# Kernel tuning notes

Hardware: AMD Instinct MI355X
Metric: run time of the kernel (lower is better)

The kernel has to match this reference:

```python
"""One layer of a chunk-causal hybrid streaming-encoder trunk (Griffin-style gated parallel merge).

Inputs:
  x : (BATCH, SEQ, D_MODEL) float32 residual stream
  p : (DEPTH, BATCH, SEQ, PLE_DIM) float32 per-layer input embeddings
  learned parameters stacked over DEPTH (see setup_inputs)
Output:
  (BATCH, SEQ, D_MODEL) float32

Per layer:
  u = RMSNorm(h); z = u @ W_in (single combined projection, columns partitioned into
  SWA q/k/v, FoX q/k/v, FoX forget-gate logits, two per-channel branch gates)
  branch A: sliding-window GQA (window 128 = 2 chunks, block-causal chunk mask) with ALiBi
            and learned per-head attention sinks, computed in banded 128-query blocks
  branch B: forgetting attention (FoX): logits + cumsum(log f) decay bias, per-frame causal,
            swept over 128-query blocks
  each branch projected to D_MODEL, merged by sigmoid gates, one output projection, residual add
  squared-ReLU MLP (pre-RMSNorm), residual add
  per-layer embedding: h += sigmoid(RMSNorm(h) @ W_g) * (p[i] @ W_p)
Final RMSNorm.
"""
import jax, jax.numpy as jnp
from jax import lax
import numpy as np

D_MODEL = 1024
BATCH = 2
SEQ = 8192
DEPTH = 1

CHUNK = 64
PLE_DIM = 256
HEAD_DIM = 64
SWA_HEADS = 8
SWA_KV_HEADS = 2
SWA_GROUP = SWA_HEADS // SWA_KV_HEADS
WINDOW = 128
SWA_BLOCK = WINDOW
FOX_HEADS = 8
FOX_BLOCK = 128
D_FF = 4 * D_MODEL
N_BRANCH = 2
RMS_EPS = 1e-6

SWA_Q = SWA_HEADS * HEAD_DIM
SWA_KV = SWA_KV_HEADS * HEAD_DIM
FOX_W = FOX_HEADS * HEAD_DIM
GATE_W = N_BRANCH * D_MODEL
SPLIT_POINTS = tuple(np.cumsum([SWA_Q, SWA_KV, SWA_KV, FOX_W, FOX_W, FOX_W, FOX_HEADS]).tolist())
D_IN = SPLIT_POINTS[-1] + GATE_W


def alibi_slopes(n_heads):
    return jnp.asarray(np.array([2.0 ** (-8.0 * (h + 1) / n_heads) for h in range(n_heads)], dtype=np.float32))


def rms_norm(x, g):
    x32 = x.astype(jnp.float32)
    y = x32 * lax.rsqrt(jnp.mean(jnp.square(x32), axis=-1, keepdims=True) + RMS_EPS)
    return (y * g.astype(jnp.float32)).astype(x.dtype)


def sliding_window_attention(q, k, v, sinks):
    """q: (B,S,SWA_HEADS,hd); k,v: (B,S,SWA_KV_HEADS,hd); sinks: (SWA_HEADS,). Returns (B,S,SWA_Q)."""
    B, S = q.shape[0], q.shape[1]
    nb = S // SWA_BLOCK
    SB = SWA_BLOCK
    qb = q.reshape(B, nb, SB, SWA_KV_HEADS, SWA_GROUP, HEAD_DIM)
    kb = k.reshape(B, nb, SB, SWA_KV_HEADS, HEAD_DIM)
    vb = v.reshape(B, nb, SB, SWA_KV_HEADS, HEAD_DIM)

    def band(t):
        prev = jnp.pad(t[:, :-1], ((0, 0), (1, 0), (0, 0), (0, 0), (0, 0)))
        return jnp.concatenate([prev, t], axis=2)

    k_band, v_band = band(kb), band(vb)
    s = jnp.einsum('bnqkgd,bnskd->bnkgqs', qb, k_band).astype(jnp.float32) * (HEAD_DIM ** -0.5)

    qi = jnp.arange(SB)[:, None] + SB
    si = jnp.arange(2 * SB)[None, :]
    chunk_diff = qi // CHUNK - si // CHUNK
    band_ok = (chunk_diff >= 0) & (chunk_diff <= WINDOW // CHUNK)
    real_key = (jnp.arange(nb)[:, None, None] > 0) | (si >= SB)[None]
    mask = band_ok[None] & real_key

    slopes = alibi_slopes(SWA_HEADS).reshape(SWA_KV_HEADS, SWA_GROUP)
    alibi = -slopes[:, :, None, None] * jnp.abs(qi - si).astype(jnp.float32)
    s = jnp.where(mask[None, :, None, None], s + alibi[None, None], -jnp.inf)

    sink = jnp.broadcast_to(sinks.astype(jnp.float32).reshape(SWA_KV_HEADS, SWA_GROUP)[None, None, :, :, None, None],
                            s.shape[:-1] + (1,))
    probs = jax.nn.softmax(jnp.concatenate([s, sink], axis=-1), axis=-1)[..., :-1]
    out = jnp.einsum('bnkgqs,bnskd->bnqkgd', probs.astype(v.dtype), v_band)
    return out.reshape(B, S, SWA_Q)


def forgetting_attention(q, k, v, f_logit):
    """FoX: q,k,v (B,S,FOX_HEADS,hd); f_logit (B,S,FOX_HEADS). Per-frame causal. Returns (B,S,FOX_W)."""
    B, S = q.shape[0], q.shape[1]
    nb = S // FOX_BLOCK
    log_f = jax.nn.log_sigmoid(f_logit.astype(jnp.float32))
    c = jnp.cumsum(log_f, axis=1)
    c_k = c.transpose(0, 2, 1)
    kh = k.transpose(0, 2, 1, 3)
    vh = v.transpose(0, 2, 1, 3)
    q_blocks = q.reshape(B, nb, FOX_BLOCK, FOX_HEADS, HEAD_DIM).transpose(1, 0, 3, 2, 4)
    c_blocks = c.reshape(B, nb, FOX_BLOCK, FOX_HEADS).transpose(1, 0, 3, 2)
    k_pos = jnp.arange(S)
    scale = HEAD_DIM ** -0.5

    def one_block(args):
        qb, cq, n = args
        s = jnp.einsum('bhqd,bhsd->bhqs', qb, kh).astype(jnp.float32) * scale
        s = s + cq[..., None] - c_k[:, :, None, :]
        q_pos = n * FOX_BLOCK + jnp.arange(FOX_BLOCK)
        s = jnp.where((k_pos[None, :] <= q_pos[:, None])[None, None], s, -jnp.inf)
        probs = jax.nn.softmax(s, axis=-1)
        return jnp.einsum('bhqs,bhsd->bhqd', probs.astype(vh.dtype), vh)

    out = lax.map(one_block, (q_blocks, c_blocks, jnp.arange(nb, dtype=jnp.int32)))
    return out.transpose(1, 0, 3, 2, 4).reshape(B, S, FOX_W)


def setup_inputs(seed: int = 0) -> dict:
    key = jax.random.key(seed)
    ks = jax.random.split(key, 18)

    def dense(k, fan_in, fan_out):
        return jax.random.normal(k, (DEPTH, fan_in, fan_out), jnp.float32) * fan_in ** -0.5

    def gain(k, shape):
        return 1.0 + 0.02 * jax.random.normal(k, shape, jnp.float32)

    return {
        "x": jax.random.normal(ks[0], (BATCH, SEQ, D_MODEL), jnp.float32),
        "p": jax.random.normal(ks[1], (DEPTH, BATCH, SEQ, PLE_DIM), jnp.float32),
        "g_mix": gain(ks[2], (DEPTH, D_MODEL)),
        "w_in": dense(ks[3], D_MODEL, D_IN),
        "b_forget": 3.0 + 0.5 * jax.random.normal(ks[4], (DEPTH, FOX_HEADS), jnp.float32),
        "swa_sinks": 0.5 * jax.random.normal(ks[5], (DEPTH, SWA_HEADS), jnp.float32),
        "w_br_swa": dense(ks[6], SWA_Q, D_MODEL),
        "w_br_fox": dense(ks[7], FOX_W, D_MODEL),
        "w_mix_out": dense(ks[8], D_MODEL, D_MODEL),
        "g_mlp": gain(ks[9], (DEPTH, D_MODEL)),
        "w_ff1": dense(ks[10], D_MODEL, D_FF),
        "w_ff2": dense(ks[11], D_FF, D_MODEL),
        "g_ple": gain(ks[12], (DEPTH, D_MODEL)),
        "w_ple_gate": dense(ks[13], D_MODEL, D_MODEL),
        "w_ple_proj": dense(ks[14], PLE_DIM, D_MODEL),
        "g_final": gain(ks[15], (D_MODEL,)),
    }


def reference(x, p, g_mix, w_in, b_forget, swa_sinks, w_br_swa, w_br_fox, w_mix_out,
              g_mlp, w_ff1, w_ff2, g_ple, w_ple_gate, w_ple_proj, g_final):
    B, S = x.shape[0], x.shape[1]
    h = x
    for i in range(DEPTH):
        u = rms_norm(h, g_mix[i])
        z = u @ w_in[i]
        q_a, k_a, v_a, q_b, k_b, v_b, f_b, gate_logits = jnp.split(z, SPLIT_POINTS, axis=-1)
        y_a = sliding_window_attention(
            q_a.reshape(B, S, SWA_HEADS, HEAD_DIM),
            k_a.reshape(B, S, SWA_KV_HEADS, HEAD_DIM),
            v_a.reshape(B, S, SWA_KV_HEADS, HEAD_DIM),
            swa_sinks[i]) @ w_br_swa[i]
        y_b = forgetting_attention(
            q_b.reshape(B, S, FOX_HEADS, HEAD_DIM),
            k_b.reshape(B, S, FOX_HEADS, HEAD_DIM),
            v_b.reshape(B, S, FOX_HEADS, HEAD_DIM),
            f_b + b_forget[i]) @ w_br_fox[i]
        gates = jax.nn.sigmoid(gate_logits).reshape(B, S, N_BRANCH, D_MODEL)
        mixed = gates[:, :, 0] * y_a + gates[:, :, 1] * y_b
        h = h + mixed @ w_mix_out[i]
        u = rms_norm(h, g_mlp[i])
        h = h + jnp.square(jax.nn.relu(u @ w_ff1[i])) @ w_ff2[i]
        ple_gate = jax.nn.sigmoid(rms_norm(h, g_ple[i]) @ w_ple_gate[i])
        h = h + ple_gate * (p[i] @ w_ple_proj[i])
    return rms_norm(h, g_final)
```

## Files before the change

kernel.hip:

```cpp
#include <hip/hip_runtime.h>
#include <hip/hip_cooperative_groups.h>
#include <cstdio>
#include <cstdint>
__device__ __forceinline__ int fresh_lane() { int l; asm volatile("v_mbcnt_lo_u32_b32 %0, -1, 0\n\tv_mbcnt_hi_u32_b32 %0, -1, %0" : "=v"(l)); return l; }

namespace pg8 {

#define PG8_LAS __attribute__((address_space(3)))
typedef unsigned short bf16_t;
typedef short bf16x8 __attribute__((ext_vector_type(8)));
typedef float f32x4 __attribute__((ext_vector_type(4)));
typedef unsigned u32x4 __attribute__((ext_vector_type(4)));
constexpr int BM = 256, BK = 64, HALF = 128, HTB = HALF * BK * 2  , STAGE_BYTES = 8 * HTB, NXCD = 8, WGM = 8;

__host__ __device__ __forceinline__ int lds_byte(int r, int c) { const int st = (r >> 4) * 2 + (c >> 5), rr = r & 15, cc = c & 31, ob = rr * 64 + cc * 2; return st * 1024 + (ob ^ (((ob >> 9) & 1) << 5)); }
__host__ __device__ __forceinline__ void stage_rc(int b, int& R, int& C) { const int st = b / 1024, sb = b % 1024, swz = sb ^ (((sb >> 9) & 1) << 5); R = (st >> 1) * 16 + swz / 64; C = (st & 1) * 32 + (swz % 64) / 2; }
__host__ __device__ __forceinline__ int perm32(int rho) { const int n = rho >> 4, i = rho & 15; return 8 * (i >> 2) + 4 * n + (i & 3); }

struct Unit { int pm, pn; };
struct Gemm { const bf16_t* A; const bf16_t* Bt; int M, N, K, lda; };

struct StaticOrder {
    int nM, nN, nwg, G, c;
    __host__ __device__ void init(int M, int N, int G_, int c_) { nM = M / BM; nN = N / BM; nwg = nM * nN; G = G_; c = c_; }
    __host__ __device__ bool next(int i, Unit& u) const {
        const long L = (long)i * G + c; if (L >= nwg) return false;
        int wgid = (int)L; { const int q = nwg / NXCD, r = nwg % NXCD, xcd = wgid % NXCD, off = wgid / NXCD; wgid = (xcd < r ? xcd * (q + 1) : r * (q + 1) + (xcd - r) * q) + off; }
        const int nig = WGM * nN, gid = wgid / nig, fm = gid * WGM, gsz = (nM - fm) < WGM ? (nM - fm) : WGM;
        u.pm = fm + ((wgid % nig) % gsz); u.pn = (wgid % nig) / gsz; return true;
    }
    __device__ __forceinline__ void a_ready(const Unit&) const {}
    __device__ __forceinline__ void done(const Unit&) const {}
};

__device__ __forceinline__ unsigned cvt_pk_bf16(float lo, float hi) { unsigned r; asm volatile("v_cvt_pk_bf16_f32 %0, %1, %2" : "=v"(r) : "v"(lo), "v"(hi)); return r; }
typedef float f32x2 __attribute__((ext_vector_type(2)));
struct OneUnit { int pm, pn; __device__ bool next(int i, Unit& u) const { if (i) return false; u.pm = pm; u.pn = pn; return true; } __device__ __forceinline__ void a_ready(const Unit&) const {} __device__ __forceinline__ void done(const Unit&) const {} };
constexpr int ZP = 4352;
constexpr float C2F = 0.125f * 1.4426950408889634f;
__device__ __forceinline__ float sigmoidf_fast(float x) { return __builtin_amdgcn_rcpf(1.0f + __builtin_amdgcn_exp2f(-1.4426950408889634f * x)); }
__device__ __forceinline__ f32x4 bf4_lo(unsigned a, unsigned b) { return (f32x4){__uint_as_float(a << 16), __uint_as_float(a & 0xffff0000u), __uint_as_float(b << 16), __uint_as_float(b & 0xffff0000u)}; }
__device__ __forceinline__ u32x4 pack8(f32x4 v0, f32x4 v1) { u32x4 w; w.x = cvt_pk_bf16(v0[0], v0[1]); w.y = cvt_pk_bf16(v0[2], v0[3]); w.z = cvt_pk_bf16(v1[0], v1[1]); w.w = cvt_pk_bf16(v1[2], v1[3]); return w; }
__device__ __forceinline__ float rstd_from_stats(const float* st, int row) { const f32x4* s = (const f32x4*)(st + (size_t)row * 16); const f32x4 a = s[0], b = s[1], c = s[2], d = s[3];
    const float t = ((a[0] + a[1]) + (a[2] + a[3])) + ((b[0] + b[1]) + (b[2] + b[3])) + ((c[0] + c[1]) + (c[2] + c[3])) + ((d[0] + d[1]) + (d[2] + d[3])); return 1.0f / sqrtf(t * (1.0f / 1024.0f) + 1e-6f); }
#define EPI_ROWS(...) _Pragma("unroll") for (int ai = 0; ai < 2; ++ai) _Pragma("unroll") for (int m = 0; m < 4; ++m) { const int row = u.pm * BM + ai * HALF + wr * 64 + m * 16 + fr; __VA_ARGS__ asm volatile("" ::: "memory"); }
#define EPI_COLS(...) _Pragma("unroll") for (int bj = 0; bj < 2; ++bj) { const int col = u.pn * BM + bj * HALF + wc * 32 + 8 * fq; const f32x4 a0 = acc[ai][bj][m][0], a1 = acc[ai][bj][m][1]; __VA_ARGS__ }
struct EpiZ { static constexpr bool PERM = true, AFTER_DRAIN = false; bf16_t* Z; unsigned* NM; int pn_off;
    __device__ __forceinline__ void operator()(const f32x4 (&acc)[2][2][4][2], const Unit& u, int wr, int wc, int fr, int fq) const {
        const int pn = u.pn + pn_off; const int mode = (pn >= 9) ? 2 : ((pn == 0 || pn == 1 || pn == 3 || pn == 4) ? 1 : 0);
        const bool nrm = (pn >= 3 && pn <= 6); float mx0 = 0.f, mx1 = 0.f;
        EPI_ROWS( bf16_t* rowp = Z + (size_t)row * ZP; EPI_COLS( f32x4 v0 = a0, v1 = a1;
            if (mode == 1) { v0 = v0 * C2F; v1 = v1 * C2F; }
            else if (mode == 2) { _Pragma("unroll") for (int e = 0; e < 4; ++e) { v0[e] = sigmoidf_fast(v0[e]); v1[e] = sigmoidf_fast(v1[e]); } }
            if (nrm) { float ss = ((v0[0] * v0[0] + v0[1] * v0[1]) + (v0[2] * v0[2] + v0[3] * v0[3])) + ((v1[0] * v1[0] + v1[1] * v1[1]) + (v1[2] * v1[2] + v1[3] * v1[3]));
                ss += __shfl_xor(ss, 16); ss += __shfl_xor(ss, 32); if (bj == 0) mx0 = fmaxf(mx0, ss); else mx1 = fmaxf(mx1, ss); }
            *(u32x4*)(rowp + col + pn_off * BM) = pack8(v0, v1); ) )
        if (nrm) {
#pragma unroll
            for (int o = 1; o < 16; o <<= 1) { mx0 = fmaxf(mx0, __shfl_xor(mx0, o)); mx1 = fmaxf(mx1, __shfl_xor(mx1, o)); }
            if (fr == 0 && fq == 0) {
                const int isk = (pn >= 5), cr = (pn - (isk ? 5 : 3)) * 4 + (wc >> 1), half = wc & 1;
                unsigned* b0 = isk ? NM + 1024 + ((u.pm >> 5) * 8 + cr) * 2 + half : NM + (u.pm * 8 + cr) * 2 + half;
                atomicMax(b0, __float_as_uint(mx0 * 1.0001f)); atomicMax(b0 + 4, __float_as_uint(mx1 * 1.0001f));
            } }
    } };
#define EPI_GROUP(NR, ...) _Pragma("unroll") for (int ai = 0; ai < 2; ++ai) _Pragma("unroll") for (int mg = 0; mg < 4; mg += NR) { __VA_ARGS__ asm volatile("" ::: "memory"); }
#define EPI_ROWOF(mm) (u.pm * BM + ai * HALF + wr * 64 + (mm) * 16 + fr)
#define EPI_COLOF(bj) (u.pn * BM + (bj) * HALF + wc * 32 + 8 * fq)
struct EpiT1 { static constexpr bool PERM = true, AFTER_DRAIN = false; const bf16_t* G; bf16_t* T;
    __device__ __forceinline__ void operator()(const f32x4 (&acc)[2][2][4][2], const Unit& u, int wr, int wc, int fr, int fq) const {
        EPI_GROUP(4, u32x4 g[4][2];
            _Pragma("unroll") for (int i = 0; i < 4; ++i) _Pragma("unroll") for (int bj = 0; bj < 2; ++bj) g[i][bj] = *(const u32x4*)(G + (size_t)EPI_ROWOF(mg + i) * ZP + EPI_COLOF(bj));
            _Pragma("unroll") for (int i = 0; i < 4; ++i) _Pragma("unroll") for (int bj = 0; bj < 2; ++bj)
                *(u32x4*)(T + (size_t)EPI_ROWOF(mg + i) * 1024 + EPI_COLOF(bj)) = pack8(acc[ai][bj][mg + i][0] * bf4_lo(g[i][bj].x, g[i][bj].y), acc[ai][bj][mg + i][1] * bf4_lo(g[i][bj].z, g[i][bj].w)); )
    } };
struct EpiMix { static constexpr bool PERM = true, AFTER_DRAIN = false; const bf16_t* G; const bf16_t* T; bf16_t* O;
    __device__ __forceinline__ void operator()(const f32x4 (&acc)[2][2][4][2], const Unit& u, int wr, int wc, int fr, int fq) const {
        EPI_GROUP(4, u32x4 g[4][2]; u32x4 t[4][2];
            _Pragma("unroll") for (int i = 0; i < 4; ++i) _Pragma("unroll") for (int bj = 0; bj < 2; ++bj) { g[i][bj] = *(const u32x4*)(G + (size_t)EPI_ROWOF(mg + i) * ZP + EPI_COLOF(bj));
                t[i][bj] = *(const u32x4*)(T + (size_t)EPI_ROWOF(mg + i) * 1024 + EPI_COLOF(bj)); }
            _Pragma("unroll") for (int i = 0; i < 4; ++i) _Pragma("unroll") for (int bj = 0; bj < 2; ++bj) {
                const f32x4 v0 = bf4_lo(t[i][bj].x, t[i][bj].y) + acc[ai][bj][mg + i][0] * bf4_lo(g[i][bj].x, g[i][bj].y), v1 = bf4_lo(t[i][bj].z, t[i][bj].w) + acc[ai][bj][mg + i][1] * bf4_lo(g[i][bj].z, g[i][bj].w);
                *(u32x4*)(O + (size_t)EPI_ROWOF(mg + i) * 1024 + EPI_COLOF(bj)) = pack8(v0, v1); } )
    } };
template <bool BASE_BF16> struct EpiRes { static constexpr bool PERM = true, AFTER_DRAIN = false; const void* base; bf16_t* hb; float* st;
    __device__ __forceinline__ void operator()(const f32x4 (&acc)[2][2][4][2], const Unit& u, int wr, int wc, int fr, int fq) const {
        EPI_GROUP(4, f32x4 b[4][2][2];
            _Pragma("unroll") for (int i = 0; i < 4; ++i) _Pragma("unroll") for (int bj = 0; bj < 2; ++bj) { const size_t off = (size_t)EPI_ROWOF(mg + i) * 1024 + EPI_COLOF(bj);
                if constexpr (BASE_BF16) { const u32x4 r = *(const u32x4*)((const bf16_t*)base + off); b[i][bj][0] = bf4_lo(r.x, r.y); b[i][bj][1] = bf4_lo(r.z, r.w); }
                else { const float* bp = (const float*)base + off; b[i][bj][0] = *(const f32x4*)bp; b[i][bj][1] = *(const f32x4*)(bp + 4); } }
            _Pragma("unroll") for (int i = 0; i < 4; ++i) { float ss = 0.f; const int row = EPI_ROWOF(mg + i);
                _Pragma("unroll") for (int bj = 0; bj < 2; ++bj) { const size_t off = (size_t)row * 1024 + EPI_COLOF(bj); const f32x4 h0 = b[i][bj][0] + acc[ai][bj][mg + i][0], h1 = b[i][bj][1] + acc[ai][bj][mg + i][1];
                    *(u32x4*)(hb + off) = pack8(h0, h1);
                    ss += ((h0[0] * h0[0] + h0[1] * h0[1]) + (h0[2] * h0[2] + h0[3] * h0[3])) + ((h1[0] * h1[0] + h1[1] * h1[1]) + (h1[2] * h1[2] + h1[3] * h1[3])); }
                ss += __shfl_xor(ss, 16); ss += __shfl_xor(ss, 32); if (fq == 0) st[(size_t)row * 16 + u.pn * 4 + wc] = ss; } )
    } };
struct EpiRelu2 { static constexpr bool PERM = true, AFTER_DRAIN = false; const float* st; bf16_t* O;
    __device__ __forceinline__ void operator()(const f32x4 (&acc)[2][2][4][2], const Unit& u, int wr, int wc, int fr, int fq) const {
        float rsv[2][4];
        _Pragma("unroll") for (int ai = 0; ai < 2; ++ai) { _Pragma("unroll") for (int m = 0; m < 4; ++m) rsv[ai][m] = rstd_from_stats(st, u.pm * BM + ai * HALF + wr * 64 + m * 16 + fr);
            asm volatile("" : "+v"(rsv[ai][0]), "+v"(rsv[ai][1]), "+v"(rsv[ai][2]), "+v"(rsv[ai][3]) :: "memory"); }
        EPI_ROWS( const float rs = rsv[ai][m]; EPI_COLS( f32x4 v0 = a0 * rs, v1 = a1 * rs;
            _Pragma("unroll") for (int e = 0; e < 4; ++e) { const float x0 = fmaxf(v0[e], 0.f), x1 = fmaxf(v1[e], 0.f); v0[e] = x0 * x0; v1[e] = x1 * x1; }
            *(u32x4*)(O + (size_t)row * 4096 + col) = pack8(v0, v1); ) )
    } };
struct EpiPP { static constexpr bool PERM = true, AFTER_DRAIN = false; bf16_t* T;
    __device__ __forceinline__ void operator()(const f32x4 (&acc)[2][2][4][2], const Unit& u, int wr, int wc, int fr, int fq) const {
        EPI_ROWS( EPI_COLS( *(u32x4*)(T + (size_t)row * 1024 + col) = pack8(a0, a1); ) )
    } };
struct EpiPle { static constexpr bool PERM = true, AFTER_DRAIN = false; const float* st_in; const bf16_t* T; const bf16_t* hsrc; float* out; float* st;
    __device__ __forceinline__ void operator()(const f32x4 (&acc)[2][2][4][2], const Unit& u, int wr, int wc, int fr, int fq) const {
        float rsv[2][4];
        _Pragma("unroll") for (int ai = 0; ai < 2; ++ai) { _Pragma("unroll") for (int m = 0; m < 4; ++m) rsv[ai][m] = rstd_from_stats(st_in, u.pm * BM + ai * HALF + wr * 64 + m * 16 + fr);
            asm volatile("" : "+v"(rsv[ai][0]), "+v"(rsv[ai][1]), "+v"(rsv[ai][2]), "+v"(rsv[ai][3]) :: "memory"); }
        EPI_GROUP(2, u32x4 hv[2][2]; u32x4 tv[2][2];
            _Pragma("unroll") for (int i = 0; i < 2; ++i) _Pragma("unroll") for (int bj = 0; bj < 2; ++bj) { const size_t off = (size_t)EPI_ROWOF(mg + i) * 1024 + EPI_COLOF(bj);
                    hv[i][bj] = *(const u32x4*)(hsrc + off); tv[i][bj] = *(const u32x4*)(T + off); }
            _Pragma("unroll") for (int i = 0; i < 2; ++i) { float ss = 0.f; const int row = EPI_ROWOF(mg + i); const float rs = rsv[ai][mg + i];
                _Pragma("unroll") for (int bj = 0; bj < 2; ++bj) { const size_t off = (size_t)row * 1024 + EPI_COLOF(bj);
                    f32x4 g0 = acc[ai][bj][mg + i][0] * rs, g1 = acc[ai][bj][mg + i][1] * rs; _Pragma("unroll") for (int e = 0; e < 4; ++e) { g0[e] = sigmoidf_fast(g0[e]); g1[e] = sigmoidf_fast(g1[e]); }
                    const f32x4 h0 = bf4_lo(hv[i][bj].x, hv[i][bj].y) + g0 * bf4_lo(tv[i][bj].x, tv[i][bj].y), h1 = bf4_lo(hv[i][bj].z, hv[i][bj].w) + g1 * bf4_lo(tv[i][bj].z, tv[i][bj].w);
                    *(f32x4*)(out + off) = h0; *(f32x4*)(out + off + 4) = h1;
                    ss += ((h0[0] * h0[0] + h0[1] * h0[1]) + (h0[2] * h0[2] + h0[3] * h0[3])) + ((h1[0] * h1[0] + h1[1] * h1[1]) + (h1[2] * h1[2] + h1[3] * h1[3])); }
                ss += __shfl_xor(ss, 16); ss += __shfl_xor(ss, 32); if (fq == 0) st[(size_t)row * 16 + u.pn * 4 + wc] = ss; } )
    } };
struct EpiNone { static constexpr bool PERM = true, AFTER_DRAIN = false; float* sink;
    __device__ __forceinline__ void operator()(const f32x4 (&acc)[2][2][4][2], const Unit& u, int wr, int wc, int fr, int fq) const {
        if (acc[0][0][0][0][0] == 1.2345e33f) sink[0] = 1.f;
    } };

template <class Epi, class Sched, bool ALIGN_EPI = false, bool SP2 = false>
__device__ __forceinline__ void gemm_phase(PG8_LAS unsigned char* lds, const Gemm g, const Sched& S, const Epi& E, const int wave_s) {
    const int tid = wave_s * 64 + fresh_lane(), wid = wave_s, lane = tid & 63, wr = wid >> 2, wc = wid & 3, fr = lane & 15, fq = lane >> 4;
    const int K = g.K, nt = K / BK;
    unsigned voffA[2], voffB[2];
#pragma unroll
    for (int i = 0; i < 2; ++i) { int R, C; stage_rc(tid * 16 + i * 8192, R, C); const int Rb = Epi::PERM ? ((R & ~31) + perm32(R & 31)) : R;
        voffA[i] = (unsigned)(R * g.lda + C) * 2u; voffB[i] = (unsigned)(Rb * K + C) * 2u; }
    const size_t kstep = (size_t)(BK * 2);
    const size_t hstepA = (size_t)HALF * g.lda * 2, hstepB = (size_t)HALF * K * 2;
    const size_t tstepA = 2 * hstepA, tstepB = 2 * hstepB;
    const unsigned ldsw = (unsigned)wid * 1024u;
    const int aoff = lds_byte(wr * 64 + fr, fq * 8), boff = lds_byte(wc * 32 + fr, fq * 8);
#define PG8_SA(b, h) (((b) * 2 + (h)) * HTB)
#define PG8_SB(b, h) ((4 + (b) * 2 + (h)) * HTB)
#define PG8_STAGE(bufoff, gbase, voff) do { _Pragma("unroll") for (int _i = 0; _i < 2; ++_i) \
        __builtin_amdgcn_global_load_lds((const unsigned*)((const char*)(gbase) + (voff)[_i]), (PG8_LAS unsigned*)(lds + (bufoff) + ldsw + _i * 8192), 16, 0, 0); } while (0)
#define PG8_LDA(dst, b, h) do { _Pragma("unroll") for (int m = 0; m < 4; ++m) _Pragma("unroll") for (int k = 0; k < 2; ++k) dst[m][k] = *(const PG8_LAS bf16x8*)(lds + PG8_SA(b, h) + aoff + m * 2048 + k * 1024); } while (0)
#define PG8_LDB(dst, b, h) do { _Pragma("unroll") for (int n = 0; n < 2; ++n) _Pragma("unroll") for (int k = 0; k < 2; ++k) dst[n][k] = *(const PG8_LAS bf16x8*)(lds + PG8_SB(b, h) + boff + n * 2048 + k * 1024); } while (0)
#define PG8_MMA(ai, bj, At, Bt) do { __builtin_amdgcn_s_setprio(1); _Pragma("unroll") for (int m = 0; m < 4; ++m) _Pragma("unroll") for (int n = 0; n < 2; ++n) _Pragma("unroll") for (int k = 0; k < 2; ++k) \
        acc[ai][bj][m][n] = __builtin_amdgcn_mfma_f32_16x16x32_bf16(Bt[n][k], At[m][k], acc[ai][bj][m][n], 0, 0, 0); __builtin_amdgcn_s_setprio(0); } while (0)
#define PG8_WAIT_V(n) asm volatile("s_waitcnt vmcnt(" #n ")" ::: "memory")
#define PG8_WAIT_L(n) asm volatile("s_waitcnt lgkmcnt(" #n ")" ::: "memory")
#define PG8_BAR __builtin_amdgcn_s_barrier()
#define PG8_SCHED __builtin_amdgcn_sched_barrier(0)
    Unit cur, nxt; int ui = 0;
    if (!S.next(0, cur)) return;
    f32x4 acc[2][2][4][2];
#pragma unroll
    for (int a = 0; a < 2; ++a)
#pragma unroll
        for (int b = 0; b < 2; ++b)
#pragma unroll
            for (int m = 0; m < 4; ++m)
#pragma unroll
                for (int n = 0; n < 2; ++n) acc[a][b][m][n] = (f32x4){0.f, 0.f, 0.f, 0.f};
    bf16x8 At[4][2], B0[2][2], B1[2][2];
    const char* cA = (const char*)g.A + (size_t)cur.pm * tstepA; const char* cB = (const char*)g.Bt + (size_t)cur.pn * tstepB;
    S.a_ready(cur);
    if constexpr (SP2) {
        PG8_STAGE(PG8_SB(0, 0), cB, voffB); PG8_STAGE(PG8_SB(0, 1), cB + hstepB, voffB); PG8_STAGE(PG8_SA(0, 0), cA, voffA); PG8_STAGE(PG8_SA(0, 1), cA + hstepA, voffA);
        if (wr == 1) PG8_BAR;
        PG8_WAIT_V(2); PG8_BAR;
        PG8_STAGE(PG8_SB(1, 0), cB + kstep, voffB); PG8_STAGE(PG8_SA(1, 0), cA + kstep, voffA); PG8_STAGE(PG8_SB(1, 1), cB + hstepB + kstep, voffB);
        PG8_WAIT_V(6); PG8_BAR;
    } else {
        PG8_STAGE(PG8_SB(0, 0), cB, voffB); PG8_STAGE(PG8_SA(0, 0), cA, voffA); PG8_STAGE(PG8_SB(0, 1), cB + hstepB, voffB); PG8_STAGE(PG8_SA(0, 1), cA + hstepA, voffA);
        if (wr == 1) PG8_BAR;
        PG8_WAIT_V(4); PG8_BAR;
        PG8_STAGE(PG8_SB(1, 0), cB + kstep, voffB); PG8_STAGE(PG8_SA(1, 0), cA + kstep, voffA); PG8_STAGE(PG8_SB(1, 1), cB + hstepB + kstep, voffB);
        PG8_WAIT_V(6); PG8_BAR;
    }
    for (;;) {
        const bool has_next = S.next(ui + 1, nxt);
        const char* nA = has_next ? (const char*)g.A + (size_t)nxt.pm * tstepA : cA; const char* nB = has_next ? (const char*)g.Bt + (size_t)nxt.pn * tstepB : cB;
        for (int t = 0; t < nt; t += 2) {
            const bool last = (t == nt - 2);
            const char* a1 = cA + (size_t)(t + 1) * kstep;
            const char* a2 = last ? nA : cA + (size_t)(t + 2) * kstep; const char* b2 = last ? nB : cB + (size_t)(t + 2) * kstep;
            const char* a3 = a2 + kstep; const char* b3 = b2 + kstep;
            if (last && has_next) S.a_ready(nxt);
            if constexpr (SP2) {
            PG8_LDB(B0, 0, 0); PG8_LDB(B1, 0, 1); PG8_SCHED; PG8_LDA(At, 0, 0); PG8_STAGE(PG8_SA(1, 1), a1 + hstepA, voffA);
            PG8_WAIT_V(8); PG8_WAIT_L(0); PG8_BAR; PG8_MMA(0, 0, At, B0); PG8_MMA(0, 1, At, B1); PG8_BAR; PG8_SCHED;
            PG8_LDA(At, 0, 1); PG8_STAGE(PG8_SB(0, 0), b2, voffB); PG8_STAGE(PG8_SB(0, 1), b2 + hstepB, voffB); PG8_STAGE(PG8_SA(0, 0), a2, voffA);
            PG8_WAIT_V(8); PG8_WAIT_L(0); PG8_BAR; PG8_MMA(1, 0, At, B0); PG8_MMA(1, 1, At, B1); PG8_BAR; PG8_SCHED;
            PG8_LDB(B0, 1, 0); PG8_LDB(B1, 1, 1); PG8_SCHED; PG8_LDA(At, 1, 0); PG8_STAGE(PG8_SA(0, 1), a2 + hstepA, voffA);
            PG8_WAIT_V(8); PG8_WAIT_L(0); PG8_BAR; PG8_MMA(0, 0, At, B0); PG8_MMA(0, 1, At, B1); PG8_BAR; PG8_SCHED;
            PG8_LDA(At, 1, 1); PG8_STAGE(PG8_SB(1, 0), b3, voffB); PG8_STAGE(PG8_SB(1, 1), b3 + hstepB, voffB); PG8_STAGE(PG8_SA(1, 0), a3, voffA);
            PG8_WAIT_V(8); PG8_WAIT_L(0); PG8_BAR; PG8_MMA(1, 0, At, B0); PG8_MMA(1, 1, At, B1); PG8_BAR; PG8_SCHED;
            } else {
            PG8_LDB(B0, 0, 0); PG8_SCHED; PG8_LDA(At, 0, 0); PG8_STAGE(PG8_SA(1, 1), a1 + hstepA, voffA);
            PG8_WAIT_L(8); PG8_BAR; PG8_WAIT_L(0); PG8_MMA(0, 0, At, B0); PG8_BAR; PG8_SCHED;
            PG8_LDB(B1, 0, 1); PG8_STAGE(PG8_SB(0, 0), b2, voffB);
            PG8_BAR; PG8_WAIT_L(0); PG8_MMA(0, 1, At, B1); PG8_BAR;
            PG8_LDA(At, 0, 1); PG8_STAGE(PG8_SA(0, 0), a2, voffA);
            PG8_BAR; PG8_WAIT_L(0); PG8_MMA(1, 0, At, B0); PG8_BAR; PG8_SCHED;
            PG8_STAGE(PG8_SB(0, 1), b2 + hstepB, voffB);
            PG8_WAIT_V(6); PG8_BAR; PG8_MMA(1, 1, At, B1); PG8_BAR;
            PG8_LDB(B0, 1, 0); PG8_SCHED; PG8_LDA(At, 1, 0); PG8_STAGE(PG8_SA(0, 1), a2 + hstepA, voffA);
            PG8_WAIT_L(8); PG8_BAR; PG8_WAIT_L(0); PG8_MMA(0, 0, At, B0); PG8_BAR; PG8_SCHED;
            PG8_LDB(B1, 1, 1); PG8_STAGE(PG8_SB(1, 0), b3, voffB);
            PG8_BAR; PG8_WAIT_L(0); PG8_MMA(0, 1, At, B1); PG8_BAR;
            PG8_LDA(At, 1, 1); PG8_STAGE(PG8_SA(1, 0), a3, voffA);
            PG8_BAR; PG8_WAIT_L(0); PG8_MMA(1, 0, At, B0); PG8_BAR; PG8_SCHED;
            PG8_STAGE(PG8_SB(1, 1), b3 + hstepB, voffB);
            PG8_WAIT_V(6); PG8_BAR; PG8_MMA(1, 1, At, B1); PG8_BAR;
            }
        }
        if constexpr (ALIGN_EPI) { if (wr == 0) PG8_BAR; }
        if constexpr (!Epi::AFTER_DRAIN) { E(acc, cur, wr, wc, fr, fq); S.done(cur); }
        if (!has_next) break;
#pragma unroll
        for (int a = 0; a < 2; ++a)
#pragma unroll
            for (int b = 0; b < 2; ++b)
#pragma unroll
                for (int m = 0; m < 4; ++m)
#pragma unroll
                    for (int n = 0; n < 2; ++n) acc[a][b][m][n] = (f32x4){0.f, 0.f, 0.f, 0.f};
        cur = nxt; cA = nA; cB = nB; ++ui;
        if constexpr (ALIGN_EPI) { if (wr == 1) PG8_BAR; }
    }
    PG8_WAIT_V(0);
    if constexpr (!ALIGN_EPI) { if (wr == 0) PG8_BAR; }
    PG8_BAR;
    if constexpr (Epi::AFTER_DRAIN) { E.fused(acc, cur, wr, wc, fr, fq, lds, wid, lane); S.done(cur); }
#undef PG8_SA
#undef PG8_SB
#undef PG8_STAGE
#undef PG8_LDA
#undef PG8_LDB
#undef PG8_MMA
#undef PG8_WAIT_V
#undef PG8_WAIT_L
#undef PG8_BAR
#undef PG8_SCHED
}
}
#ifndef PG8_SP2
#define PG8_SP2 true
#endif
#ifndef PG8_ALIGN
#define PG8_ALIGN true
#endif
#include <hip/hip_bf16.h>
#include <cmath>
namespace attn_body {
using bf16=__hip_bfloat16;
using bf16x8=__attribute__((ext_vector_type(8)))short;
using s16x4=__attribute__((ext_vector_type(4)))short;
using f32x16=__attribute__((ext_vector_type(16)))float;
using u32x4=__attribute__((ext_vector_type(4)))unsigned;
constexpr int BATCH=2,SEQ=8192,D=64,DM=4352;
constexpr int NW=8,QBLK=32,QB=QBLK*NW,KVBLK=64,NQB=SEQ/QB;
constexpr int ATTN_PITCH=DM, ATTN_UNIT_ROWS=QB;
__device__ __forceinline__ int crow(int r,int hi){return (r&3)+8*(r>>2)+4*hi;}
#define SBAR() __builtin_amdgcn_sched_barrier(0)
__device__ __forceinline__ void cmask(f32x16&p0,f32x16&p1,int jb,int qrel,int hi){
  const float NEG=-INFINITY; int kb=64*jb+4*hi;
  #pragma unroll
  for(int r=0;r<16;++r){int kv=kb+(r&3)+8*(r>>2); if(kv>qrel)p0[r]=NEG; if(kv+32>qrel)p1[r]=NEG;}
}

constexpr int NSLOT=3, SLOTB=8192; typedef float f32x4v __attribute__((ext_vector_type(4))); constexpr int LDS_BIAS=86016;
// ... 324 lines not shown
__device__ __forceinline__ unsigned xb_xcc_id() { return (unsigned)__builtin_amdgcn_s_getreg((3 << 11) | 20) & 0xFu; }
#define XB_SPIN(cond, bar) do { unsigned _sp = 0; while (cond) { __builtin_amdgcn_s_sleep(1); \
    if ((++_sp & 255u) == 0u) { if (xb_ld(&(bar)[XB_TMO])) break; if (_sp > XB_SPIN_CAP) { atomicAdd(&(bar)[XB_TMO], 1u); break; } } } } while (0)

struct XcdBarrier {
    unsigned* bar; unsigned x;
    volatile LAS unsigned* st;
};

__device__ __forceinline__ XcdBarrier xcd_barrier_post(unsigned* bar, volatile LAS unsigned* st) {
    XcdBarrier b; b.bar = bar; b.x = xb_xcc_id(); b.st = st;
    if (threadIdx.x == 0) (void)xb_add(&bar[XB_XCNT(b.x)], 1u);
    return b;
}
__device__ __forceinline__ void xcd_barrier_complete(unsigned* bar, unsigned x, unsigned& nloc, unsigned& nx) {
    const unsigned G = gridDim.x * gridDim.y * gridDim.z;
    unsigned sum, cnt, mine, sp = 0u;
    for (;;) {
        sum = 0u; cnt = 0u; mine = 0u;
#pragma unroll
        for (unsigned j = 0; j < 16; ++j) { const unsigned c = xb_ld(&bar[XB_XCNT(j)]); sum += c; cnt += (c > 0u) ? 1u : 0u; mine = (j == x) ? c : mine; }
        if (sum == G) break;
        __builtin_amdgcn_s_sleep(1);
        if ((++sp & 255u) == 0u) { if (xb_ld(&bar[XB_TMO])) break; if (sp > XB_SPIN_CAP) { atomicAdd(&bar[XB_TMO], 1u); break; } }
    }
    nloc = mine > 0u ? mine : 1u; nx = cnt > 0u ? cnt : 1u;
}

__device__ __forceinline__ void xcd_barrier(const XcdBarrier& b, const bool t0) {
    asm volatile("s_waitcnt vmcnt(0)" ::: "memory");
    __syncthreads();
    if (t0) {
        unsigned* bar = b.bar;
        __builtin_amdgcn_s_waitcnt(0);
        unsigned nloc = b.st[0], nx = b.st[1];
        if (nloc == 0u) { xcd_barrier_complete(bar, b.x, nloc, nx); b.st[0] = nloc; b.st[1] = nx; }
        const unsigned old = xb_add(&bar[XB_XSUB(b.x)], 1u);
        const unsigned gen = old / nloc;
        if (old + 1u == (gen + 1u) * nloc) {
            __builtin_amdgcn_fence(__ATOMIC_RELEASE, "agent");
            asm volatile("s_waitcnt vmcnt(0)" ::: "memory");
            const unsigned og = xb_add(&bar[XB_TOP], 1u);
            const unsigned tg = og / nx;
            if (og + 1u == (tg + 1u) * nx) xb_add(&bar[XB_TOPGEN], 1u);
            else XB_SPIN(xb_ld(&bar[XB_TOPGEN]) == tg, bar);
            __builtin_amdgcn_fence(__ATOMIC_ACQUIRE, "agent");
            xb_add(&bar[XB_XGEN(b.x)], 1u);
            asm volatile("s_waitcnt vmcnt(0)" ::: "memory");
        } else {
            XB_SPIN(xb_ld(&bar[XB_XGEN(b.x)]) == gen, bar);
            __builtin_amdgcn_fence(__ATOMIC_ACQUIRE, "agent");
            asm volatile("s_waitcnt vmcnt(0)" ::: "memory");
        }
    }
    __syncthreads();
}
struct Frame {
    LAS unsigned char* lds; int wave, vcu, G;
};
__device__ __forceinline__ void p0_transpose_item(const float* W, int ldw, int K, int N, int split, int extra, const float* gs, bf16* WT, LAS float* scr, int item, int lane) {
    const int nblk = N / 32, kb = item / nblk, nb = item % nblk, k0 = 64 * kb, n0 = 32 * nb, s0 = n0 + (n0 >= split ? extra : 0);
    const float* src = W + (size_t)(k0 + (lane >> 5)) * ldw + s0 + (lane & 31);
    float w[32];
#pragma unroll
    for (int i = 0; i < 32; ++i) w[i] = src[(size_t)(2 * i) * ldw];
    const int c = lane & 7;
    f32x4 g0 = (f32x4){1.f, 1.f, 1.f, 1.f}, g1 = g0;
    if (gs) { g0 = *(const f32x4*)(gs + k0 + 8 * c); g1 = *(const f32x4*)(gs + k0 + 8 * c + 4); }
#pragma unroll
    for (int i = 0; i < 32; ++i) scr[(2 * i + (lane >> 5)) * 33 + (lane & 31)] = w[i];
    LDS_WAIT(); asm volatile("" ::: "memory");
#pragma unroll
    for (int j = 0; j < 4; ++j) { const int n = (lane >> 3) + 8 * j; const LAS float* s = scr + (8 * c) * 33 + n;
        v4u o; o.x = pk2(s[0 * 33] * g0.x, s[1 * 33] * g0.y); o.y = pk2(s[2 * 33] * g0.z, s[3 * 33] * g0.w); o.z = pk2(s[4 * 33] * g1.x, s[5 * 33] * g1.y); o.w = pk2(s[6 * 33] * g1.z, s[7 * 33] * g1.w);
        *(GAS v4u*)(WT + (size_t)(n0 + n) * K + k0 + 8 * c) = o; }
    LDS_WAIT(); asm volatile("" ::: "memory");
}
struct Args { const float* in[16]; float* out; unsigned char* ws; };
constexpr int WF_OFF = 8 * 8704;

__global__ void __launch_bounds__(NWAVES * 64, 2) mk_fwd(Args args) {
    extern __shared__ __attribute__((aligned(16))) unsigned char lds[];
    cg::grid_group grid = cg::this_grid();
    Frame F;
    F.lds = (LAS unsigned char*)lds;
    F.wave = __builtin_amdgcn_readfirstlane((int)threadIdx.x >> 6);
    F.G = gridDim.x; { const int bx = blockIdx.x; F.vcu = (F.G % 8 == 0) ? (bx % 8) * (F.G / 8) + bx / 8 : bx; }
    unsigned char* ws = args.ws;
    const float* x = args.in[0]; const float* p_in = args.in[1]; const float* g_mix = args.in[2]; const float* w_in = args.in[3]; const float* b_forget = args.in[4];
    const float* sinks = args.in[5]; const float* w_br_swa = args.in[6]; const float* w_br_fox = args.in[7]; const float* w_mix = args.in[8]; const float* g_mlp = args.in[9];
    const float* w_ff1 = args.in[10]; const float* w_ff2 = args.in[11]; const float* g_ple = args.in[12]; const float* w_pg = args.in[13]; const float* w_pp = args.in[14]; const float* g_final = args.in[15];
    float* out = args.out;
    bf16 *WIN_t = (bf16*)(ws + WS_WIN), *WA_t = (bf16*)(ws + WS_WA), *WB_t = (bf16*)(ws + WS_WB), *WMIX_t = (bf16*)(ws + WS_WMIX), *W1_t = (bf16*)(ws + WS_W1), *W2_t = (bf16*)(ws + WS_W2), *WG_t = (bf16*)(ws + WS_WG), *WP_t = (bf16*)(ws + WS_WP);
    float *LF = (float*)(ws + WS_LF), *CB = (float*)(ws + WS_CB), *ST1 = (float*)(ws + WS_ST1), *ST2 = (float*)(ws + WS_ST2), *ST3 = (float*)(ws + WS_ST3);
    bf16 *PB = (bf16*)(ws + WS_PB), *XN = (bf16*)(ws + WS_XN), *HN = (bf16*)(ws + WS_HN), *Z = (bf16*)(ws + WS_Z), *HB = (bf16*)(ws + WS_Z); bf16* PP = (bf16*)(ws + WS_Z);
    unsigned* NM = (unsigned*)(ws + WS_NM);
    const int gw = F.vcu * NWAVES + F.wave, NGW = F.G * NWAVES;

    for (int u = threadIdx.x; u < 128; u += NWAVES * 64) ((LAS unsigned*)(F.lds + RING_BYTES))[u] = 0u;
    __syncthreads();
    XcdBarrier bar = xcd_barrier_post((unsigned*)(ws + WS_CTL), (volatile LAS unsigned*)(F.lds + MISC_OFF) + 8);
#define GRID_BAR() do { const int l_ = fresh_lane(); xcd_barrier(bar, (F.wave == 0) && (l_ == 0)); } while (0)
    {
        const int p0_tid = threadIdx.x, p0_lane = p0_tid & 63;
        for (int i = blockIdx.x * (NWAVES * 64) + p0_tid; i < 1024 + 32; i += F.G * NWAVES * 64) NM[i] = 0u;
        LAS float* wfT = (LAS float*)(F.lds + WF_OFF);
        for (int i = p0_tid; i < 8 * D; i += NWAVES * 64) { const int k = i >> 3, h = i & 7; wfT[h * 1024 + k] = g_mix[k] * w_in[(size_t)k * DIN_SRC + 2304 + h]; }
        __syncthreads();
        f32x4 gm4[4];
#pragma unroll
        for (int j = 0; j < 4; ++j) gm4[j] = ((const GAS f32x4*)g_mix)[64 * j + p0_lane];
        const float bfg = b_forget[p0_lane & 7];
        f32x4 v[4];
        if (gw < M) { const GAS f32x4* xr = (const GAS f32x4*)(x + (size_t)gw * D) + p0_lane;
#pragma unroll
            for (int j = 0; j < 4; ++j) v[j] = xr[64 * j]; }
        for (int m = gw; m < M; m += NGW) {
            f32x4 vn[4]; const int mn = (m + NGW < M) ? m + NGW : m;
            { const GAS f32x4* xr = (const GAS f32x4*)(x + (size_t)mn * D) + p0_lane;
#pragma unroll
              for (int j = 0; j < 4; ++j) vn[j] = xr[64 * j]; }
            float ss = 0.f;
#pragma unroll
            for (int j = 0; j < 4; ++j) ss += (v[j].x * v[j].x + v[j].y * v[j].y) + (v[j].z * v[j].z + v[j].w * v[j].w);
            float a8[8];
#pragma unroll
            for (int h = 0; h < 8; ++h) { float a = 0.f;
#pragma unroll
                for (int j = 0; j < 4; ++j) { const f32x4 w = ((const LAS f32x4*)wfT)[h * 256 + 64 * j + p0_lane]; a += (v[j].x * w.x + v[j].y * w.y) + (v[j].z * w.z + v[j].w * w.w); }
                a8[h] = a; }
#pragma unroll
            for (int o = 1; o < 64; o <<= 1) { ss += __shfl_xor(ss, o);
#pragma unroll
                for (int h = 0; h < 8; ++h) a8[h] += __shfl_xor(a8[h], o); }
            const float rstd = 1.f / sqrtf(ss * (1.f / D) + RMS_EPS);
            float fsel = a8[0];
#pragma unroll
            for (int h = 1; h < 8; ++h) fsel = (p0_lane == h) ? a8[h] : fsel;
            if (p0_lane < 8) { const float xf = fsel * rstd + bfg; const float ls = fminf(xf, 0.f) - log1pf(expf(-fabsf(xf)));
                LF[(size_t)((m >> 13) * 8 + p0_lane) * T + (m & (T - 1))] = ls; }
            GAS unsigned long long* o8 = (GAS unsigned long long*)(XN + (size_t)m * D) + p0_lane;
#pragma unroll
            for (int j = 0; j < 4; ++j) { const f32x4 y = v[j] * rstd * gm4[j];
                o8[64 * j] = (unsigned long long)pk2(y.x, y.y) | ((unsigned long long)pk2(y.z, y.w) << 32); }
#pragma unroll
            for (int j = 0; j < 4; ++j) v[j] = vn[j];
        }
        for (int i = gw * 64 + p0_lane; i < M * PLE / 32; i += NGW * 64) { f32x4 a[8];
#pragma unroll
            for (int q = 0; q < 4; ++q) { a[2 * q] = ((const GAS f32x4*)p_in)[2 * (i + q * (M * PLE / 32))]; a[2 * q + 1] = ((const GAS f32x4*)p_in)[2 * (i + q * (M * PLE / 32)) + 1]; }
#pragma unroll
            for (int q = 0; q < 4; ++q) { v4u o; o.x = pk2(a[2 * q].x, a[2 * q].y); o.y = pk2(a[2 * q].z, a[2 * q].w); o.z = pk2(a[2 * q + 1].x, a[2 * q + 1].y); o.w = pk2(a[2 * q + 1].z, a[2 * q + 1].w); ((GAS v4u*)PB)[i + q * (M * PLE / 32)] = o; } }
        LAS float* scr = (LAS float*)(F.lds + F.wave * 8704);
        constexpr int I_IN = (D / 64) * (NZ / 32), I_A = (512 / 64) * (D / 32), I_MIX = (D / 64) * (D / 32), I_1 = (D / 64) * (FF / 32), I_2 = (FF / 64) * (D / 32), I_P = (PLE / 64) * (D / 32);
        constexpr int NITEMS = I_IN + 2 * I_A + I_MIX + I_1 + I_2 + I_MIX + I_P;
        for (int it = gw; it < NITEMS; it += NGW) {
            int r = it;
            if (r < I_IN) { p0_transpose_item(w_in, DIN_SRC, D, NZ, 2304, 8, nullptr, WIN_t, scr, r, p0_lane); continue; } r -= I_IN;
            if (r < I_A) { p0_transpose_item(w_br_swa, D, 512, D, 1 << 30, 0, nullptr, WA_t, scr, r, p0_lane); continue; } r -= I_A;
            if (r < I_A) { p0_transpose_item(w_br_fox, D, 512, D, 1 << 30, 0, nullptr, WB_t, scr, r, p0_lane); continue; } r -= I_A;
            if (r < I_MIX) { p0_transpose_item(w_mix, D, D, D, 1 << 30, 0, nullptr, WMIX_t, scr, r, p0_lane); continue; } r -= I_MIX;
            if (r < I_1) { p0_transpose_item(w_ff1, FF, D, FF, 1 << 30, 0, g_mlp, W1_t, scr, r, p0_lane); continue; } r -= I_1;
            if (r < I_2) { p0_transpose_item(w_ff2, D, FF, D, 1 << 30, 0, nullptr, W2_t, scr, r, p0_lane); continue; } r -= I_2;
            if (r < I_MIX) { p0_transpose_item(w_pg, D, D, D, 1 << 30, 0, g_ple, WG_t, scr, r, p0_lane); continue; } r -= I_MIX;
            p0_transpose_item(w_pp, D, PLE, D, 1 << 30, 0, nullptr, WP_t, scr, r, p0_lane);
        }
    }
    grid.sync();

    for (int bh = blockIdx.x; bh < 16; bh += gridDim.x) {
        const int c_lane = fresh_lane(), c_tid = F.wave * 64 + c_lane;
        const GAS f32x4* src = (const GAS f32x4*)(LF + (size_t)bh * T) + c_tid * 4;
        f32x4 v[4]; float run = 0.f;
#pragma unroll
        for (int j = 0; j < 4; ++j) { v[j] = src[j];
#pragma unroll
            for (int e = 0; e < 4; ++e) { run += v[j][e]; v[j][e] = run; } }
        float sc = run;
#pragma unroll
        for (int o = 1; o < 64; o <<= 1) { const float n = __shfl_up(sc, o); if (c_lane >= o) sc += n; }
        LAS float* wt = (LAS float*)F.lds;
        if (c_lane == 63) wt[F.wave] = sc;
        __syncthreads();
        float woff = 0.f;
        for (int w = 0; w < F.wave; ++w) woff += wt[w];
        const float off = woff + sc - run;
        GAS f32x4* dst = (GAS f32x4*)(CB + (size_t)bh * T) + c_tid * 4;
#pragma unroll
        for (int j = 0; j < 4; ++j) dst[j] = (v[j] + off) * (-LOG2E);
        __syncthreads();
    }
    {
        pg8::Gemm g{XN, WIN_t, M, NZ, D, D}; pg8::StaticOrder S; S.init(M, NZ, F.G, (int)blockIdx.x);
        pg8::EpiZ E{Z, NM, 0};
        pg8::gemm_phase<pg8::EpiZ, pg8::StaticOrder, PG8_ALIGN, PG8_SP2>(F.lds, g, S, E, F.wave);
    }
    GRID_BAR();

    {
        unsigned* qctr = (unsigned*)(ws + WS_CTL) + 3584;
        volatile LAS unsigned* qslot = (volatile LAS unsigned*)(F.lds + RING_BYTES + 16);
        for (;;) {
            { const int l_ = fresh_lane(); if (F.wave == 0 && l_ == 0) qslot[0] = __hip_atomic_fetch_add(qctr, 1u, __ATOMIC_RELAXED, __HIP_MEMORY_SCOPE_AGENT); }
            __syncthreads();
            const int idx = __builtin_amdgcn_readfirstlane((int)qslot[0]);
            __syncthreads();
            if (idx >= 64 + 512 + 512) break;
            if (idx < 64) {
                continue;
            } else if (idx < 64 + 512) {
                const int j = idx - 64, qb = 31 - (j >> 4), bh = j & 15, b = bh >> 3, h = bh & 7;
                const attn_body::bf16* Zb = (const attn_body::bf16*)Z + (size_t)b * T * NZ;
                const attn_body::bf16* Qh = Zb + 768 + h * 64; const attn_body::bf16* Kh = Zb + 1280 + h * 64; const attn_body::bf16* Vh = Zb + 1792 + h * 64;
                const float* cb = CB + (size_t)bh * T;
                const float km = sqrtf(__uint_as_float(NM[1024 + bh * 2]) + __uint_as_float(NM[1024 + bh * 2 + 1]));
                const int pmA = b * 32 + qb;
                const float qkA = 2.04f * km * sqrtf(__uint_as_float(NM[(pmA * 8 + h) * 2]) + __uint_as_float(NM[(pmA * 8 + h) * 2 + 1]));
                attn_body::attn_unit<24>(F.wave, qb, Qh, Kh, Vh, (attn_body::bf16*)Qh, cb, qkA, (char*)lds);
            } else {
                const int j = idx - 64 - 512, bh = j >> 5, qb = j & 31, b = bh >> 3, h = bh & 7;
                const attn_body::bf16* Zb = (const attn_body::bf16*)Z + (size_t)b * T * NZ;
                const attn_body::bf16* Qh = Zb + h * 64; const attn_body::bf16* Kh = Zb + 512 + (h >> 2) * 64; const attn_body::bf16* Vh = Zb + 640 + (h >> 2) * 64;
                const float slope2 = exp2f(-(float)(h + 1)) * LOG2E, sink2 = sinks[h] * LOG2E;
                attn_body::swa_unit(F.wave, qb, Qh, Kh, Vh, (attn_body::bf16*)Qh, slope2, sink2, (char*)lds);
            }
        }
    }
    GRID_BAR();

    {
        pg8::StaticOrder S; S.init(M, D, F.G, (int)blockIdx.x);
        { pg8::Gemm g{Z, WA_t, M, D, 512, NZ}; pg8::EpiT1 E{Z + 2304, (bf16*)out}; pg8::gemm_phase<pg8::EpiT1, pg8::StaticOrder, PG8_ALIGN, PG8_SP2>(F.lds, g, S, E, F.wave); }
        { pg8::Gemm g{Z + 768, WB_t, M, D, 512, NZ}; pg8::EpiMix E{Z + 3328, (const bf16*)out, XN}; pg8::gemm_phase<pg8::EpiMix, pg8::StaticOrder, PG8_ALIGN, PG8_SP2>(F.lds, g, S, E, F.wave); }
    }
    GRID_BAR();

    {
        pg8::Gemm g{XN, WMIX_t, M, D, D, D}; pg8::StaticOrder S; S.init(M, D, F.G, (int)blockIdx.x);
        pg8::EpiRes<false> E{x, HN, ST1};
        pg8::gemm_phase<pg8::EpiRes<false>, pg8::StaticOrder, PG8_ALIGN, PG8_SP2>(F.lds, g, S, E, F.wave);
    }
    GRID_BAR();

    {
        pg8::Gemm g{HN, W1_t, M, FF, D, D}; pg8::StaticOrder S; S.init(M, FF, F.G, (int)blockIdx.x);
        pg8::EpiRelu2 E{ST1, HB};
        pg8::gemm_phase<pg8::EpiRelu2, pg8::StaticOrder, PG8_ALIGN, PG8_SP2>(F.lds, g, S, E, F.wave);
    }
    GRID_BAR();

    {
        pg8::Gemm g{HB, W2_t, M, D, FF, FF}; pg8::StaticOrder S; S.init(M, D, F.G, (int)blockIdx.x);
        pg8::EpiRes<true> E{HN, XN, ST2};
        pg8::gemm_phase<pg8::EpiRes<true>, pg8::StaticOrder, PG8_ALIGN, PG8_SP2>(F.lds, g, S, E, F.wave);
    }
    GRID_BAR();

    {
        pg8::StaticOrder S; S.init(M, D, F.G, (int)blockIdx.x);
        { pg8::Gemm g{PB, WP_t, M, D, PLE, PLE}; pg8::EpiPP E{PP}; pg8::gemm_phase<pg8::EpiPP, pg8::StaticOrder, PG8_ALIGN, PG8_SP2>(F.lds, g, S, E, F.wave); }
        { pg8::Gemm g{XN, WG_t, M, D, D, D}; pg8::EpiPle E{ST2, PP, XN, out, ST3}; pg8::gemm_phase<pg8::EpiPle, pg8::StaticOrder, PG8_ALIGN, PG8_SP2>(F.lds, g, S, E, F.wave); }
    }
    GRID_BAR();

    const int f_lane = fresh_lane();
    for (int m = gw; m < M; m += NGW) {
        float t = (f_lane < 16) ? ST3[(size_t)m * 16 + f_lane] : 0.f;
        const float rstd = 1.f / sqrtf(wave_sum(t) * (1.f / D) + RMS_EPS);
        GAS f32x4* xr = (GAS f32x4*)(out + (size_t)m * D) + f_lane;
#pragma unroll
        for (int j = 0; j < 4; ++j) { const f32x4 gm = ((const GAS f32x4*)g_final)[64 * j + f_lane]; xr[64 * j] = xr[64 * j] * rstd * gm; }
    }
}

extern "C" void kernel_launch(void* const* d_in, const int* in_sizes, int n_in, void* d_out, int out_size, void* d_ws, size_t ws_size, hipStream_t stream) {
    static int grid = 0;
    if (grid == 0) {
        if (n_in != 16 || in_sizes[0] != M * D || out_size != M * D || ws_size < WS_END) { fprintf(stderr, "kernel_launch: unexpected shapes (n_in %d, in0 %d, out %d, ws %zu); nothing launched\n", n_in, n_in > 0 ? in_sizes[0] : -1, out_size, ws_size); grid = -1; return; }
        int dev = 0, cus = 0, per_cu = 0;
        if (hipGetDevice(&dev) != hipSuccess || hipDeviceGetAttribute(&cus, hipDeviceAttributeMultiprocessorCount, dev) != hipSuccess) { grid = -1; return; }
        if (hipFuncSetAttribute((const void*)mk_fwd, hipFuncAttributeMaxDynamicSharedMemorySize, LDS_BYTES) != hipSuccess) { fprintf(stderr, "kernel_launch: hipFuncSetAttribute failed\n"); grid = -1; return; }
        if (hipOccupancyMaxActiveBlocksPerMultiprocessor(&per_cu, (const void*)mk_fwd, NWAVES * 64, LDS_BYTES) != hipSuccess || per_cu < 1) { fprintf(stderr, "kernel_launch: occupancy query failed (%d)\n", per_cu); (void)hipGetLastError(); per_cu = 1; }
        if (per_cu > 1) per_cu = 1;
        grid = cus * per_cu;
    }
    if (grid < 0) return;
    if (hipMemsetAsync((char*)d_ws + WS_CTL, 0, CTL_ZERO_BYTES, stream) != hipSuccess) { fprintf(stderr, "kernel_launch: memset failed\n"); return; }
    Args a{};
    for (int i = 0; i < 16; ++i) a.in[i] = (const float*)d_in[i];
    a.out = (float*)d_out; a.ws = (unsigned char*)d_ws;
    void* kargs[] = {&a};
    hipError_t e = hipLaunchCooperativeKernel((const void*)mk_fwd, dim3(grid), dim3(NWAVES * 64), kargs, LDS_BYTES, stream);
    if (e != hipSuccess) fprintf(stderr, "kernel_launch: cooperative launch failed: %s (grid %d)\n", hipGetErrorString(e), grid);
}
```

Measured before the change: 780.6 us.

## Overlap weight transposes with input GEMM tail and store PLE residual as bf16

```diff
diff --git a/kernel.hip b/kernel.hip
--- a/kernel.hip
+++ b/kernel.hip
@@ -108,7 +108,7 @@
     __device__ __forceinline__ void operator()(const f32x4 (&acc)[2][2][4][2], const Unit& u, int wr, int wc, int fr, int fq) const {
         EPI_ROWS( EPI_COLS( *(u32x4*)(T + (size_t)row * 1024 + col) = pack8(a0, a1); ) )
     } };
-struct EpiPle { static constexpr bool PERM = true, AFTER_DRAIN = false; const float* st_in; const bf16_t* T; const bf16_t* hsrc; float* out; float* st;
+struct EpiPle { static constexpr bool PERM = true, AFTER_DRAIN = false; const float* st_in; const bf16_t* T; const bf16_t* hsrc; bf16_t* out; float* st;
     __device__ __forceinline__ void operator()(const f32x4 (&acc)[2][2][4][2], const Unit& u, int wr, int wc, int fr, int fq) const {
         float rsv[2][4];
         _Pragma("unroll") for (int ai = 0; ai < 2; ++ai) { _Pragma("unroll") for (int m = 0; m < 4; ++m) rsv[ai][m] = rstd_from_stats(st_in, u.pm * BM + ai * HALF + wr * 64 + m * 16 + fr);
@@ -120,7 +120,7 @@
                 _Pragma("unroll") for (int bj = 0; bj < 2; ++bj) { const size_t off = (size_t)row * 1024 + EPI_COLOF(bj);
                     f32x4 g0 = acc[ai][bj][mg + i][0] * rs, g1 = acc[ai][bj][mg + i][1] * rs; _Pragma("unroll") for (int e = 0; e < 4; ++e) { g0[e] = sigmoidf_fast(g0[e]); g1[e] = sigmoidf_fast(g1[e]); }
                     const f32x4 h0 = bf4_lo(hv[i][bj].x, hv[i][bj].y) + g0 * bf4_lo(tv[i][bj].x, tv[i][bj].y), h1 = bf4_lo(hv[i][bj].z, hv[i][bj].w) + g1 * bf4_lo(tv[i][bj].z, tv[i][bj].w);
-                    *(f32x4*)(out + off) = h0; *(f32x4*)(out + off + 4) = h1;
+                    *(u32x4*)(out + off) = pack8(h0, h1);
                     ss += ((h0[0] * h0[0] + h0[1] * h0[1]) + (h0[2] * h0[2] + h0[3] * h0[3])) + ((h1[0] * h1[0] + h1[1] * h1[1]) + (h1[2] * h1[2] + h1[3] * h1[3])); }
                 ss += __shfl_xor(ss, 16); ss += __shfl_xor(ss, 32); if (fq == 0) st[(size_t)row * 16 + u.pn * 4 + wc] = ss; } )
     } };
@@ -751,19 +751,8 @@
 #pragma unroll
             for (int q = 0; q < 4; ++q) { v4u o; o.x = pk2(a[2 * q].x, a[2 * q].y); o.y = pk2(a[2 * q].z, a[2 * q].w); o.z = pk2(a[2 * q + 1].x, a[2 * q + 1].y); o.w = pk2(a[2 * q + 1].z, a[2 * q + 1].w); ((GAS v4u*)PB)[i + q * (M * PLE / 32)] = o; } }
         LAS float* scr = (LAS float*)(F.lds + F.wave * 8704);
-        constexpr int I_IN = (D / 64) * (NZ / 32), I_A = (512 / 64) * (D / 32), I_MIX = (D / 64) * (D / 32), I_1 = (D / 64) * (FF / 32), I_2 = (FF / 64) * (D / 32), I_P = (PLE / 64) * (D / 32);
-        constexpr int NITEMS = I_IN + 2 * I_A + I_MIX + I_1 + I_2 + I_MIX + I_P;
-        for (int it = gw; it < NITEMS; it += NGW) {
-            int r = it;
-            if (r < I_IN) { p0_transpose_item(w_in, DIN_SRC, D, NZ, 2304, 8, nullptr, WIN_t, scr, r, p0_lane); continue; } r -= I_IN;
-            if (r < I_A) { p0_transpose_item(w_br_swa, D, 512, D, 1 << 30, 0, nullptr, WA_t, scr, r, p0_lane); continue; } r -= I_A;
-            if (r < I_A) { p0_transpose_item(w_br_fox, D, 512, D, 1 << 30, 0, nullptr, WB_t, scr, r, p0_lane); continue; } r -= I_A;
-            if (r < I_MIX) { p0_transpose_item(w_mix, D, D, D, 1 << 30, 0, nullptr, WMIX_t, scr, r, p0_lane); continue; } r -= I_MIX;
-            if (r < I_1) { p0_transpose_item(w_ff1, FF, D, FF, 1 << 30, 0, g_mlp, W1_t, scr, r, p0_lane); continue; } r -= I_1;
-            if (r < I_2) { p0_transpose_item(w_ff2, D, FF, D, 1 << 30, 0, nullptr, W2_t, scr, r, p0_lane); continue; } r -= I_2;
-            if (r < I_MIX) { p0_transpose_item(w_pg, D, D, D, 1 << 30, 0, g_ple, WG_t, scr, r, p0_lane); continue; } r -= I_MIX;
-            p0_transpose_item(w_pp, D, PLE, D, 1 << 30, 0, nullptr, WP_t, scr, r, p0_lane);
-        }
+        constexpr int I_IN = (D / 64) * (NZ / 32);
+        for (int it = gw; it < I_IN; it += NGW) p0_transpose_item(w_in, DIN_SRC, D, NZ, 2304, 8, nullptr, WIN_t, scr, it, p0_lane);
     }
     grid.sync();
 
@@ -793,6 +782,26 @@
         pg8::Gemm g{XN, WIN_t, M, NZ, D, D}; pg8::StaticOrder S; S.init(M, NZ, F.G, (int)blockIdx.x);
         pg8::EpiZ E{Z, NM, 0};
         pg8::gemm_phase<pg8::EpiZ, pg8::StaticOrder, PG8_ALIGN, PG8_SP2>(F.lds, g, S, E, F.wave);
+    }
+    {
+        const int nfive = (M / 256) * (NZ / 256) - 4 * F.G;
+        const int nconv = (nfive > 0 && nfive < F.G) ? F.G - nfive : F.G, cidx = (nfive > 0 && nfive < F.G) ? (int)blockIdx.x - nfive : (int)blockIdx.x;
+        if (cidx >= 0) {
+            const int w_lane = fresh_lane();
+            LAS float* scr = (LAS float*)(F.lds + F.wave * 8704);
+            constexpr int I_A = (512 / 64) * (D / 32), I_MIX = (D / 64) * (D / 32), I_1 = (D / 64) * (FF / 32), I_2 = (FF / 64) * (D / 32), I_P = (PLE / 64) * (D / 32);
+            constexpr int NITEMS = 2 * I_A + I_MIX + I_1 + I_2 + I_MIX + I_P;
+            for (int it = cidx * NWAVES + F.wave; it < NITEMS; it += nconv * NWAVES) {
+                int r = it;
+                if (r < I_A) { p0_transpose_item(w_br_swa, D, 512, D, 1 << 30, 0, nullptr, WA_t, scr, r, w_lane); continue; } r -= I_A;
+                if (r < I_A) { p0_transpose_item(w_br_fox, D, 512, D, 1 << 30, 0, nullptr, WB_t, scr, r, w_lane); continue; } r -= I_A;
+                if (r < I_MIX) { p0_transpose_item(w_mix, D, D, D, 1 << 30, 0, nullptr, WMIX_t, scr, r, w_lane); continue; } r -= I_MIX;
+                if (r < I_1) { p0_transpose_item(w_ff1, FF, D, FF, 1 << 30, 0, g_mlp, W1_t, scr, r, w_lane); continue; } r -= I_1;
+                if (r < I_2) { p0_transpose_item(w_ff2, D, FF, D, 1 << 30, 0, nullptr, W2_t, scr, r, w_lane); continue; } r -= I_2;
+                if (r < I_MIX) { p0_transpose_item(w_pg, D, D, D, 1 << 30, 0, g_ple, WG_t, scr, r, w_lane); continue; } r -= I_MIX;
+                p0_transpose_item(w_pp, D, PLE, D, 1 << 30, 0, nullptr, WP_t, scr, r, w_lane);
+            }
+        }
     }
     GRID_BAR();
 
@@ -858,7 +867,7 @@
     {
         pg8::StaticOrder S; S.init(M, D, F.G, (int)blockIdx.x);
         { pg8::Gemm g{PB, WP_t, M, D, PLE, PLE}; pg8::EpiPP E{PP}; pg8::gemm_phase<pg8::EpiPP, pg8::StaticOrder, PG8_ALIGN, PG8_SP2>(F.lds, g, S, E, F.wave); }
-        { pg8::Gemm g{XN, WG_t, M, D, D, D}; pg8::EpiPle E{ST2, PP, XN, out, ST3}; pg8::gemm_phase<pg8::EpiPle, pg8::StaticOrder, PG8_ALIGN, PG8_SP2>(F.lds, g, S, E, F.wave); }
+        { pg8::Gemm g{XN, WG_t, M, D, D, D}; pg8::EpiPle E{ST2, PP, XN, HN, ST3}; pg8::gemm_phase<pg8::EpiPle, pg8::StaticOrder, PG8_ALIGN, PG8_SP2>(F.lds, g, S, E, F.wave); }
     }
     GRID_BAR();
 
@@ -866,9 +875,12 @@
     for (int m = gw; m < M; m += NGW) {
         float t = (f_lane < 16) ? ST3[(size_t)m * 16 + f_lane] : 0.f;
         const float rstd = 1.f / sqrtf(wave_sum(t) * (1.f / D) + RMS_EPS);
+        const GAS v2u* hr = (const GAS v2u*)(HN + (size_t)m * D) + f_lane;
         GAS f32x4* xr = (GAS f32x4*)(out + (size_t)m * D) + f_lane;
 #pragma unroll
-        for (int j = 0; j < 4; ++j) { const f32x4 gm = ((const GAS f32x4*)g_final)[64 * j + f_lane]; xr[64 * j] = xr[64 * j] * rstd * gm; }
+        for (int j = 0; j < 4; ++j) { const v2u hv = hr[64 * j]; const f32x4 gm = ((const GAS f32x4*)g_final)[64 * j + f_lane];
+            const f32x4 hf = (f32x4){__uint_as_float(hv.x << 16), __uint_as_float(hv.x & 0xffff0000u), __uint_as_float(hv.y << 16), __uint_as_float(hv.y & 0xffff0000u)};
+            xr[64 * j] = hf * rstd * gm; }
     }
 }
 
```

Result: faster. 759.8 us (-2.7%).
